# Optimization experiments

Hardware: AMD Instinct MI355X
Metric: run time of the kernel (lower is better)

The kernel has to match this reference:

```python
"""Interleaved hybrid decoder trunk: stick-breaking attention / chunked causal spatial-gating MLP,
each followed by a causal depthwise-conv gated FFN, DeepNorm post-LayerNorm residuals.

Inputs:  x (BATCH, SEQ, D_MODEL) float32 plus per-layer parameters (stacked by sub-layer type).
Output:  (BATCH, SEQ, D_MODEL).
Layer i uses token mixer (i mod 2): 0 = stick-breaking attention, 1 = chunked gMLP spatial gating.
"""
import jax, jax.numpy as jnp
from jax import lax

D_MODEL = 1024
BATCH = 32
SEQ = 2048
DEPTH = 4

N_MIXERS = 2
SB_HEADS = 16
SB_HEAD_DIM = D_MODEL // SB_HEADS
Q_BLOCK = 128
GMLP_WIDTH = 2 * D_MODEL
GMLP_GROUPS = 8
GMLP_CHUNK = 128
D_FF = ((8 * D_MODEL // 3 + 127) // 128) * 128
CONV_WIDTH = 3
LN_EPS = 1e-5
DEEPNORM_ALPHA = (2 * DEPTH) ** 0.25
DEEPNORM_BETA = (8 * DEPTH) ** -0.25
N_ATTN_LAYERS = (DEPTH + 1) // 2
N_GMLP_LAYERS = DEPTH // 2


def layer_norm(h, g, b):
    hf = h.astype(jnp.float32)
    mu = jnp.mean(hf, axis=-1, keepdims=True)
    var = jnp.mean(jnp.square(hf - mu), axis=-1, keepdims=True)
    y = (hf - mu) * lax.rsqrt(var + LN_EPS)
    return (y * g.astype(jnp.float32) + b.astype(jnp.float32)).astype(h.dtype)


def stick_breaking_attention(h, w_in, w_out):
    """h: (B,S,D). A[t,s] = beta_ts * prod_{s<j<t}(1-beta_tj), strictly causal, no positions."""
    B, S, _ = h.shape
    qkv = (h @ w_in).reshape(B, S, 3, SB_HEADS, SB_HEAD_DIM)
    q = jnp.transpose(qkv[:, :, 0], (0, 2, 1, 3))
    k = jnp.transpose(qkv[:, :, 1], (0, 2, 1, 3))
    v = jnp.transpose(qkv[:, :, 2], (0, 2, 1, 3))
    scale = SB_HEAD_DIM ** -0.5
    outs = []
    for blk in range(S // Q_BLOCK):
        q0 = blk * Q_BLOCK
        k_end = q0 + Q_BLOCK
        qb = q[:, :, q0:k_end]
        kb = k[:, :, :k_end]
        vb = v[:, :, :k_end]
        z = jnp.einsum('bhqd,bhkd->bhqk', qb, kb).astype(jnp.float32) * scale
        t_idx = q0 + jnp.arange(Q_BLOCK)[:, None]
        s_idx = jnp.arange(k_end)[None, :]
        causal = s_idx < t_idx
        log_beta = jax.nn.log_sigmoid(z)
        log_one_minus = jnp.where(causal, jax.nn.log_sigmoid(-z), 0.0)
        suffix = lax.cumsum(log_one_minus, axis=3, reverse=True) - log_one_minus
        a = jnp.where(causal, jnp.exp(log_beta + suffix), 0.0)
        outs.append(jnp.einsum('bhqk,bhkd->bhqd', a.astype(vb.dtype), vb))
    o = jnp.concatenate(outs, axis=2)
    o = jnp.transpose(o, (0, 2, 1, 3)).reshape(B, S, D_MODEL)
    return o @ w_out


def chunked_spatial_gating(h, w_in, ln_g, ln_b, w_s, b_s, w_out):
    """gMLP spatial gating within 128-position chunks, causal lower-triangular W_s per channel group."""
    B, S, _ = h.shape
    zz = jax.nn.gelu(h @ w_in)
    u, v = zz[..., :GMLP_WIDTH], zz[..., GMLP_WIDTH:]
    v = layer_norm(v, ln_g, ln_b)
    v = v.reshape(B, S // GMLP_CHUNK, GMLP_CHUNK, GMLP_GROUPS, GMLP_WIDTH // GMLP_GROUPS)
    tri = jnp.tril(jnp.ones((GMLP_CHUNK, GMLP_CHUNK), dtype=bool))
    w_causal = jnp.where(tri[None], w_s, 0.0).astype(v.dtype)
    s = jnp.einsum('gts,bnsgc->bntgc', w_causal, v)
    s = s + jnp.transpose(b_s, (1, 0))[None, None, :, :, None].astype(s.dtype)
    s = s.reshape(B, S, GMLP_WIDTH)
    return (u * s) @ w_out


def causal_depthwise_conv(a, w, b):
    """a: (B,S,C); w: (CONV_WIDTH,C); y[t] = sum_k w[k] * a[t-(CONV_WIDTH-1)+k] + b."""
    S = a.shape[1]
    pad = CONV_WIDTH - 1
    ap = jnp.pad(a, ((0, 0), (pad, 0), (0, 0)))
    y = b
    for tap in range(CONV_WIDTH):
        y = y + w[tap] * ap[:, tap:tap + S]
    return y


def conv_gated_ffn(h, w_up, conv_w, conv_b, w_down):
    a = h @ w_up
    a = causal_depthwise_conv(a, conv_w, conv_b)
    gate, val = a[..., :D_FF], a[..., D_FF:]
    return (jax.nn.silu(gate) * val) @ w_down


def setup_inputs(seed: int = 0) -> dict:
    key = jax.random.key(seed)
    ks = jax.random.split(key, 20)
    f32 = jnp.float32
    D, E, G, C, F = D_MODEL, GMLP_WIDTH, GMLP_GROUPS, GMLP_CHUNK, D_FF
    nrm = lambda k, shape, std: jax.random.normal(k, shape, f32) * std
    x = nrm(ks[0], (BATCH, SEQ, D), 1.0)
    attn_qk = nrm(ks[1], (N_ATTN_LAYERS, D, 2 * D), D ** -0.5)
    attn_v = nrm(ks[2], (N_ATTN_LAYERS, D, D), D ** -0.5 * DEEPNORM_BETA)
    attn_w_in = jnp.concatenate([attn_qk, attn_v], axis=-1)
    attn_w_out = nrm(ks[3], (N_ATTN_LAYERS, D, D), D ** -0.5 * DEEPNORM_BETA)
    gmlp_w_in = nrm(ks[4], (N_GMLP_LAYERS, D, 2 * E), D ** -0.5)
    gmlp_ln_g = 1.0 + nrm(ks[5], (N_GMLP_LAYERS, E), 0.02)
    gmlp_ln_b = nrm(ks[6], (N_GMLP_LAYERS, E), 0.02)
    gmlp_w_s = nrm(ks[7], (N_GMLP_LAYERS, G, C, C), C ** -0.5)
    gmlp_b_s = 1.0 + nrm(ks[8], (N_GMLP_LAYERS, G, C), 0.02)
    gmlp_w_out = nrm(ks[9], (N_GMLP_LAYERS, E, D), E ** -0.5 * DEEPNORM_BETA)
    ffn_w_up = nrm(ks[10], (DEPTH, D, 2 * F), D ** -0.5)
    ffn_conv_w = nrm(ks[11], (DEPTH, CONV_WIDTH, 2 * F), CONV_WIDTH ** -0.5)
    ffn_conv_b = nrm(ks[12], (DEPTH, 2 * F), 0.01)
    ffn_w_down = nrm(ks[13], (DEPTH, F, D), F ** -0.5 * DEEPNORM_BETA)
    ln_mix_g = 1.0 + nrm(ks[14], (DEPTH, D), 0.02)
    ln_mix_b = nrm(ks[15], (DEPTH, D), 0.02)
    ln_ffn_g = 1.0 + nrm(ks[16], (DEPTH, D), 0.02)
    ln_ffn_b = nrm(ks[17], (DEPTH, D), 0.02)
    return {"x": x, "attn_w_in": attn_w_in, "attn_w_out": attn_w_out,
            "gmlp_w_in": gmlp_w_in, "gmlp_ln_g": gmlp_ln_g, "gmlp_ln_b": gmlp_ln_b,
            "gmlp_w_s": gmlp_w_s, "gmlp_b_s": gmlp_b_s, "gmlp_w_out": gmlp_w_out,
            "ffn_w_up": ffn_w_up, "ffn_conv_w": ffn_conv_w, "ffn_conv_b": ffn_conv_b,
            "ffn_w_down": ffn_w_down, "ln_mix_g": ln_mix_g, "ln_mix_b": ln_mix_b,
            "ln_ffn_g": ln_ffn_g, "ln_ffn_b": ln_ffn_b}


def reference(x, attn_w_in, attn_w_out, gmlp_w_in, gmlp_ln_g, gmlp_ln_b, gmlp_w_s, gmlp_b_s,
              gmlp_w_out, ffn_w_up, ffn_conv_w, ffn_conv_b, ffn_w_down,
              ln_mix_g, ln_mix_b, ln_ffn_g, ln_ffn_b):
    h = x
    for i in range(DEPTH):
        j = i // N_MIXERS
        if i % N_MIXERS == 0:
            m = stick_breaking_attention(h, attn_w_in[j], attn_w_out[j])
        else:
            m = chunked_spatial_gating(h, gmlp_w_in[j], gmlp_ln_g[j], gmlp_ln_b[j],
                                       gmlp_w_s[j], gmlp_b_s[j], gmlp_w_out[j])
        h = layer_norm(DEEPNORM_ALPHA * h + m, ln_mix_g[i], ln_mix_b[i])
        f = conv_gated_ffn(h, ffn_w_up[i], ffn_conv_w[i], ffn_conv_b[i], ffn_w_down[i])
        h = layer_norm(DEEPNORM_ALPHA * h + f, ln_ffn_g[i], ln_ffn_b[i])
    return h
```

## Files before the change

kernel.hip:

```cpp
#include <hip/hip_runtime.h>
#include <hip/hip_cooperative_groups.h>
#include <cstdio>
#include <cstdint>
namespace cg = cooperative_groups;
__device__ __forceinline__ int opaque_tid() { int t = threadIdx.x; asm volatile("" : "+v"(t)); return t; }
namespace pg8 {
#define PG8_LAS __attribute__((address_space(3)))
typedef unsigned short bf16_t;
typedef short bf16x8 __attribute__((ext_vector_type(8)));
typedef float f32x4 __attribute__((ext_vector_type(4)));
typedef unsigned u32x4 __attribute__((ext_vector_type(4)));
constexpr int BM = 256, BK = 64, HALF = 128, HTB = HALF * BK * 2  , STAGE_BYTES = 8 * HTB, NXCD = 8, WGM = 8;

__host__ __device__ __forceinline__ int lds_byte(int r, int c) { const int st = (r >> 4) * 2 + (c >> 5), rr = r & 15, cc = c & 31, ob = rr * 64 + cc * 2; return st * 1024 + (ob ^ (((ob >> 9) & 1) << 5)); }
__host__ __device__ __forceinline__ void stage_rc(int b, int& R, int& C) { const int st = b / 1024, sb = b % 1024, swz = sb ^ (((sb >> 9) & 1) << 5); R = (st >> 1) * 16 + swz / 64; C = (st & 1) * 32 + (swz % 64) / 2; }
__host__ __device__ __forceinline__ int perm32(int rho) { const int n = rho >> 4, i = rho & 15; return 8 * (i >> 2) + 4 * n + (i & 3); }

struct Unit { int pm, pn; };
struct Gemm { const bf16_t* A; const bf16_t* Bt; int M, N, K; };

struct StaticOrder {
    int nM, nN, nwg, G, c, rev = 0;
    __host__ __device__ void init(int M, int N, int G_, int c_) { nM = M / BM; nN = N / BM; nwg = nM * nN; G = G_; c = c_; }
    __host__ __device__ bool next(int i, Unit& u) const {
// ... 49 lines not shown
                asm volatile("" ::: "memory"); }
    }
};

template <int CTRL> __device__ __forceinline__ float dpp_mov(float old, float src) {
    return __builtin_bit_cast(float, __builtin_amdgcn_update_dpp(__builtin_bit_cast(int, old), __builtin_bit_cast(int, src), CTRL, 0xf, 0xf, false));
}
struct SeqOrder {
    int G, c;
    __device__ bool next(int i, Unit& u) const { if (i >= 22) return false; int it, step;
        if (i < 16) { it = c + G * (i >> 3); step = i & 7; } else { const int v = 6 * c + (i - 16); it = 512 + (v >> 3); step = v & 7; }
        u.pn = it >> 5; u.pm = 8 * (it & 31) + step; return true; }
    __device__ __forceinline__ void a_ready(const Unit&) const {}
    __device__ __forceinline__ void done(const Unit&) const {}
};
struct EpiConv {
    static constexpr bool PERM = true, AFTER_DRAIN = false;
    bf16_t* O; const float* cw; const float* cb; PG8_LAS unsigned char* hl; int ldo, ncol2, nfeat; float* ht;
    __device__ __forceinline__ void operator()(const f32x4 (&acc)[2][2][4][2], const Unit& u, int wr, int wc, int fr, int fq) const {
        const int lcol = wc * 32 + 8 * fq;
        { const int t = opaque_tid();
          if (t < 256) { const int p = t >> 5, ch = t & 31, pp = p & 3; const float* src = (pp < 3 ? cw + pp * ncol2 : cb) + (p >> 2) * nfeat + 128 * u.pn + 4 * ch;
              *(PG8_LAS f32x4*)(hl + 10240 + (p * 128 + 4 * ch) * 4) = *(const f32x4*)src; } }
        float* const htu = ht + (size_t)(u.pm * 22 + u.pn) * 1024;
        if (fr >= 14) {
#pragma unroll
            for (int ai = 0; ai < 2; ++ai) { const int k = 2 * ai + wr;
                if (k < 3) { PG8_LAS unsigned char* hp = hl + k * 2048 + (fr - 14) * 1024 + lcol * 4;
#pragma unroll
                    for (int bj = 0; bj < 2; ++bj)
#pragma unroll
                        for (int n = 0; n < 2; ++n) *(PG8_LAS f32x4*)(hp + bj * 512 + n * 16) = acc[ai][bj][3][n]; }
                else {
#pragma unroll
                    for (int bj = 0; bj < 2; ++bj)
#pragma unroll
                        for (int n = 0; n < 2; ++n) *(f32x4*)(htu + (2 + fr - 14) * 256 + bj * 128 + lcol + 4 * n) = acc[ai][bj][3][n]; } }
        }
        if (wr == 0 && fr < 2) {
#pragma unroll
            for (int bj = 0; bj < 2; ++bj)
#pragma unroll
                for (int n = 0; n < 2; ++n) *(f32x4*)(htu + fr * 256 + bj * 128 + lcol + 4 * n) = acc[0][bj][0][n];
        }
        asm volatile("s_waitcnt lgkmcnt(0)" ::: "memory"); __builtin_amdgcn_s_barrier(); asm volatile("" ::: "memory");
#pragma unroll
        for (int n = 0; n < 2; ++n) {
            const int f = 128 * u.pn + lcol + 4 * n;
            PG8_LAS const float* const wl = (PG8_LAS const float*)(hl + 10240) + lcol + 4 * n;
            const f32x4 wg0 = *(PG8_LAS const f32x4*)(wl), wg1 = *(PG8_LAS const f32x4*)(wl + 128), wg2 = *(PG8_LAS const f32x4*)(wl + 256), bg = *(PG8_LAS const f32x4*)(wl + 384);
            const f32x4 wv0 = *(PG8_LAS const f32x4*)(wl + 512), wv1 = *(PG8_LAS const f32x4*)(wl + 640), wv2 = *(PG8_LAS const f32x4*)(wl + 768), bv = *(PG8_LAS const f32x4*)(wl + 896);
#pragma unroll
            for (int ai = 0; ai < 2; ++ai) {
                const int k = 2 * ai + wr;
                const int rslot = k > 0 ? k - 1 : 0;
                PG8_LAS const unsigned char* hp = hl + rslot * 2048 + (lcol + 4 * n) * 4;
                f32x4 hg2 = *(PG8_LAS const f32x4*)hp, hv2 = *(PG8_LAS const f32x4*)(hp + 512), hg1 = *(PG8_LAS const f32x4*)(hp + 1024), hv1 = *(PG8_LAS const f32x4*)(hp + 1536);
                if (k == 0) { hg2 = (f32x4){0.f, 0.f, 0.f, 0.f}; hv2 = hg2; hg1 = hg2; hv1 = hg2; }
#pragma unroll
                for (int m = 0; m < 4; ++m) {
                    float r[4];
#pragma unroll
                    for (int e = 0; e < 4; ++e) {
                        const float xg = acc[ai][0][m][n][e], xv = acc[ai][1][m][n][e];
                        float o1g, o2g, o1v, o2v;
                        if (m == 0) { o1g = hg1[e]; o2g = fr == 0 ? hg2[e] : hg1[e]; o1v = hv1[e]; o2v = fr == 0 ? hv2[e] : hv1[e]; }
                        else { const float pgv = acc[ai][0][m > 0 ? m - 1 : 0][n][e], pvv = acc[ai][1][m > 0 ? m - 1 : 0][n][e];
                            o1g = dpp_mov<0x121>(pgv, pgv); o2g = dpp_mov<0x122>(pgv, pgv); o1v = dpp_mov<0x121>(pvv, pvv); o2v = dpp_mov<0x122>(pvv, pvv); }
                        const float p1g = dpp_mov<0x111>(o1g, xg), p2g = dpp_mov<0x112>(o2g, xg), p1v = dpp_mov<0x111>(o1v, xv), p2v = dpp_mov<0x112>(o2v, xv);
                        const float yg = bg[e] + wg2[e] * xg + wg1[e] * p1g + wg0[e] * p2g;
                        const float yv = bv[e] + wv2[e] * xv + wv1[e] * p1v + wv0[e] * p2v;
                        r[e] = yg * __builtin_amdgcn_rcpf(1.0f + __builtin_amdgcn_exp2f(-1.4426950408889634f * yg)) * yv;
                    }
                    u32x2e w; w.x = cvt_pk_bf16(r[0], r[1]); w.y = cvt_pk_bf16(r[2], r[3]);
                    *(u32x2e*)(O + (size_t)(u.pm * BM + ai * HALF + wr * 64 + m * 16 + fr) * ldo + f) = w;
                }
            }
        }
    }
};

struct EpiResLn {
    static constexpr bool PERM = false, AFTER_DRAIN = false;
    const float* base; float* out; const float* pms; const float* pg; const float* pb; float* st; float* ms; const float* cg; const float* cbeta; bf16_t* hb; unsigned* gcnt; unsigned tgt0; int last; PG8_LAS unsigned char* xl; int rev;
    static constexpr int ldc = 1024; static constexpr float alpha = 1.681792830507429f, eps = 1e-5f;
    __device__ __forceinline__ void operator()(f32x4 (&acc)[2][2][4][2], const Unit& u, int wr, int wc, int fr, int fq) const {
        asm volatile("" : "+v"(fr), "+v"(fq));
        typedef float f32x2s __attribute__((ext_vector_type(2)));
        PG8_LAS float* const sl = (PG8_LAS float*)xl; PG8_LAS float* const gl = (PG8_LAS float*)(xl + 8192);
        const int col0 = u.pn * BM + wc * 32 + 4 * fq, lc0 = wc * 32 + 4 * fq;
        { const int t = opaque_tid();
          if (t < 256) { const int which = t >> 6, c4 = 4 * (t & 63); f32x4 v = (which & 1) ? (f32x4){0.f, 0.f, 0.f, 0.f} : (f32x4){1.f, 1.f, 1.f, 1.f};
              if (which >= 2) v = *(const f32x4*)((which == 2 ? cg : cbeta) + u.pn * BM + c4);
              else if (pms) v = *(const f32x4*)((which ? pb : pg) + u.pn * BM + c4);
              *(PG8_LAS f32x4*)(gl + which * 256 + c4) = v; } }
        float mu[8], rs[8];
#pragma unroll
        for (int i = 0; i < 8; ++i) { mu[i] = 0.f; rs[i] = 1.f;
            if (pms) { const f32x2s v = *(const f32x2s*)(pms + ((size_t)u.pm * BM + (i >> 2) * HALF + wr * 64 + (i & 3) * 16 + fr) * 2); mu[i] = v.x; rs[i] = v.y; } }
        f32x4 nb[4];
        { const size_t off = ((size_t)u.pm * BM + wr * 64 + fr) * ldc + col0;
#pragma unroll
          for (int q = 0; q < 4; ++q) nb[q] = *(const f32x4*)(base + off + (q >> 1) * HALF + (q & 1) * 16); }
        asm volatile("s_waitcnt lgkmcnt(0)" ::: "memory"); __builtin_amdgcn_s_barrier(); asm volatile("" ::: "memory");
#pragma unroll
        for (int i = 0; i < 8; ++i) { const int ai = i >> 2, m = i & 3; const int lrow = ai * HALF + wr * 64 + m * 16 + fr; const size_t off = ((size_t)u.pm * BM + lrow) * ldc + col0;
            f32x4 cur[4];
#pragma unroll
            for (int q = 0; q < 4; ++q) cur[q] = nb[q];
            if (i < 7) { const int lr2 = ((i + 1) >> 2) * HALF + wr * 64 + ((i + 1) & 3) * 16 + fr; const size_t off2 = ((size_t)u.pm * BM + lr2) * ldc + col0;
#pragma unroll
                for (int q = 0; q < 4; ++q) nb[q] = *(const f32x4*)(base + off2 + (q >> 1) * HALF + (q & 1) * 16); }
            asm volatile("" ::: "memory");
            float rsum = 0.f, rq = 0.f;
#pragma unroll
            for (int q = 0; q < 4; ++q) { const int bj = q >> 1, n = q & 1;
                const f32x4 g4 = *(PG8_LAS const f32x4*)(gl + lc0 + bj * HALF + n * 16), b4 = *(PG8_LAS const f32x4*)(gl + 256 + lc0 + bj * HALF + n * 16);
                const f32x4 h = (cur[q] - mu[i]) * rs[i] * g4 + b4;
                const f32x4 y = h * alpha + acc[ai][bj][m][n];
                acc[ai][bj][m][n] = y;
                if (!last) *(f32x4*)(out + off + bj * HALF + n * 16) = y;
                rsum += (y[0] + y[1]) + (y[2] + y[3]); rq += (y[0] * y[0] + y[1] * y[1]) + (y[2] * y[2] + y[3] * y[3]); }
            rsum += __shfl_xor(rsum, 16); rsum += __shfl_xor(rsum, 32); rq += __shfl_xor(rq, 16); rq += __shfl_xor(rq, 32);
            if (fq == 0) { sl[(lrow * 4 + wc) * 2] = rsum; sl[(lrow * 4 + wc) * 2 + 1] = rq; }
            asm volatile("" ::: "memory"); }
        asm volatile("s_waitcnt lgkmcnt(0)" ::: "memory"); __builtin_amdgcn_s_barrier(); asm volatile("" ::: "memory");
        const int t = opaque_tid();
        if (t < 256) { const f32x4 a = *(PG8_LAS const f32x4*)(sl + t * 8), b = *(PG8_LAS const f32x4*)(sl + t * 8 + 4);
            const float ssum = (a[0] + a[2]) + (b[0] + b[2]), ssq = (a[1] + a[3]) + (b[1] + b[3]);
            __hip_atomic_store((unsigned long long*)(st + ((size_t)u.pm * BM + t) * 8 + u.pn * 2), ((unsigned long long)__float_as_uint(ssq) << 32) | __float_as_uint(ssum), __ATOMIC_RELAXED, __HIP_MEMORY_SCOPE_AGENT); }
        asm volatile("s_waitcnt vmcnt(0) lgkmcnt(0)" ::: "memory"); __builtin_amdgcn_s_barrier(); asm volatile("" ::: "memory");
        if (t == 0) {
            unsigned* const ctr = gcnt + 64 * (blockIdx.x & 7); const unsigned target = tgt0 + 32u * (unsigned)((rev ? 3 - ((u.pm >> 3) & 3) : ((u.pm >> 3) & 3)) + 1);
            __hip_atomic_fetch_add(ctr, 1u, __ATOMIC_RELAXED, __HIP_MEMORY_SCOPE_AGENT);
            while (__hip_atomic_load(ctr, __ATOMIC_RELAXED, __HIP_MEMORY_SCOPE_AGENT) < target) __builtin_amdgcn_s_sleep(1);
        }
        __builtin_amdgcn_s_barrier(); asm volatile("" ::: "memory");
        if (t < 256) { const size_t row = (size_t)u.pm * BM + t;
            float s = 0.f, q = 0.f;
#pragma unroll
            for (int k4 = 0; k4 < 4; ++k4) { const unsigned long long w = __hip_atomic_load((const unsigned long long*)(st + row * 8 + 2 * k4), __ATOMIC_RELAXED, __HIP_MEMORY_SCOPE_AGENT);
                s += __uint_as_float((unsigned)w); q += __uint_as_float((unsigned)(w >> 32)); }
            const float mean = s * (1.f / 1024.f), rstd = 1.f / sqrtf(q * (1.f / 1024.f) - mean * mean + eps);
            *(PG8_LAS f32x2s*)(sl + 2 * t) = (f32x2s){mean, rstd};
            if (u.pn == 0) *(f32x2s*)(ms + row * 2) = (f32x2s){mean, rstd}; }
        asm volatile("s_waitcnt lgkmcnt(0)" ::: "memory"); __builtin_amdgcn_s_barrier(); asm volatile("" ::: "memory");
#pragma unroll
        for (int i = 0; i < 8; ++i) { const int ai = i >> 2, m = i & 3; const int lrow = ai * HALF + wr * 64 + m * 16 + fr; const size_t off = ((size_t)u.pm * BM + lrow) * ldc + col0;
            const f32x2s mr = *(PG8_LAS const f32x2s*)(sl + 2 * lrow);
#pragma unroll
            for (int q = 0; q < 4; ++q) { const int bj = q >> 1, n = q & 1;
                const f32x4 g4 = *(PG8_LAS const f32x4*)(gl + 512 + lc0 + bj * HALF + n * 16), b4 = *(PG8_LAS const f32x4*)(gl + 768 + lc0 + bj * HALF + n * 16);
                const f32x4 o = (acc[ai][bj][m][n] - mr.x) * mr.y * g4 + b4;
                if (last) *(f32x4*)(out + off + bj * HALF + n * 16) = o;
                else { u32x2e w; w.x = cvt_pk_bf16(o[0], o[1]); w.y = cvt_pk_bf16(o[2], o[3]); *(u32x2e*)(hb + off + bj * HALF + n * 16) = w; } }
            asm volatile("" ::: "memory"); }
    }
};

template <class Epi, class Sched, bool ALIGN_EPI = false, bool SP2 = false>
__device__ __forceinline__ void gemm_phase(PG8_LAS unsigned char* lds, const Gemm g, const Sched& S, const Epi& E) {
    const int tid = opaque_tid(), wid = __builtin_amdgcn_readfirstlane(tid >> 6), lane = tid & 63, wr = wid >> 2, wc = wid & 3, fr = lane & 15, fq = lane >> 4;
    const int K = g.K, nt = K / BK;
    unsigned voffA[2], voffB[2];
#pragma unroll
    for (int i = 0; i < 2; ++i) { int R, C; stage_rc(tid * 16 + i * 8192, R, C); const int Rb = Epi::PERM ? ((R & ~31) + perm32(R & 31)) : R;
        voffA[i] = (unsigned)(R * K + C) * 2u; voffB[i] = (unsigned)(Rb * K + C) * 2u; }
    const size_t kstep = (size_t)(BK * 2);
    const size_t hstep = (size_t)HALF * K * 2;
    const size_t tstep = 2 * hstep;
    const unsigned ldsw = (unsigned)wid * 1024u;
    const int aoff = lds_byte(wr * 64 + fr, fq * 8), boff = lds_byte(wc * 32 + fr, fq * 8);
#define PG8_SA(b, h) (((b) * 2 + (h)) * HTB)
#define PG8_SB(b, h) ((4 + (b) * 2 + (h)) * HTB)
#define PG8_STAGE(bufoff, gbase, voff) do { _Pragma("unroll") for (int _i = 0; _i < 2; ++_i) \
        __builtin_amdgcn_global_load_lds((const unsigned*)((const char*)(gbase) + (voff)[_i]), (PG8_LAS unsigned*)(lds + (bufoff) + ldsw + _i * 8192), 16, 0, 0); } while (0)
#define PG8_LDA(dst, b, h) do { _Pragma("unroll") for (int m = 0; m < 4; ++m) _Pragma("unroll") for (int k = 0; k < 2; ++k) dst[m][k] = *(const PG8_LAS bf16x8*)(lds + PG8_SA(b, h) + aoff + m * 2048 + k * 1024); } while (0)
#define PG8_LDB(dst, b, h) do { _Pragma("unroll") for (int n = 0; n < 2; ++n) _Pragma("unroll") for (int k = 0; k < 2; ++k) dst[n][k] = *(const PG8_LAS bf16x8*)(lds + PG8_SB(b, h) + boff + n * 2048 + k * 1024); } while (0)
#define PG8_MMA(ai, bj, At, Bt) do { __builtin_amdgcn_s_setprio(1); _Pragma("unroll") for (int m = 0; m < 4; ++m) _Pragma("unroll") for (int n = 0; n < 2; ++n) _Pragma("unroll") for (int k = 0; k < 2; ++k) \
        acc[ai][bj][m][n] = __builtin_amdgcn_mfma_f32_16x16x32_bf16(Bt[n][k], At[m][k], acc[ai][bj][m][n], 0, 0, 0); __builtin_amdgcn_s_setprio(0); } while (0)
#define PG8_WAIT_V(n) asm volatile("s_waitcnt vmcnt(" #n ")" ::: "memory")
#define PG8_WAIT_L(n) asm volatile("s_waitcnt lgkmcnt(" #n ")" ::: "memory")
#define PG8_BAR __builtin_amdgcn_s_barrier()
#define PG8_SCHED __builtin_amdgcn_sched_barrier(0)
    Unit cur, nxt; int ui = 0;
    if (!S.next(0, cur)) return;
    f32x4 acc[2][2][4][2];
#pragma unroll
    for (int a = 0; a < 2; ++a)
#pragma unroll
        for (int b = 0; b < 2; ++b)
#pragma unroll
            for (int m = 0; m < 4; ++m)
#pragma unroll
                for (int n = 0; n < 2; ++n) acc[a][b][m][n] = (f32x4){0.f, 0.f, 0.f, 0.f};
    bf16x8 At[4][2], B0[2][2], B1[2][2];
    const char* cA = (const char*)g.A + (size_t)cur.pm * tstep; const char* cB = (const char*)g.Bt + (size_t)cur.pn * tstep;
    S.a_ready(cur);
    if constexpr (SP2) {
        PG8_STAGE(PG8_SB(0, 0), cB, voffB); PG8_STAGE(PG8_SB(0, 1), cB + hstep, voffB); PG8_STAGE(PG8_SA(0, 0), cA, voffA); PG8_STAGE(PG8_SA(0, 1), cA + hstep, voffA);
        if (wr == 1) PG8_BAR;
        PG8_WAIT_V(2); PG8_BAR;
        PG8_STAGE(PG8_SB(1, 0), cB + kstep, voffB); PG8_STAGE(PG8_SA(1, 0), cA + kstep, voffA); PG8_STAGE(PG8_SB(1, 1), cB + hstep + kstep, voffB);
        PG8_WAIT_V(6); PG8_BAR;
    } else {
        PG8_STAGE(PG8_SB(0, 0), cB, voffB); PG8_STAGE(PG8_SA(0, 0), cA, voffA); PG8_STAGE(PG8_SB(0, 1), cB + hstep, voffB); PG8_STAGE(PG8_SA(0, 1), cA + hstep, voffA);
        if (wr == 1) PG8_BAR;
        PG8_WAIT_V(4); PG8_BAR;
        PG8_STAGE(PG8_SB(1, 0), cB + kstep, voffB); PG8_STAGE(PG8_SA(1, 0), cA + kstep, voffA); PG8_STAGE(PG8_SB(1, 1), cB + hstep + kstep, voffB);
        PG8_WAIT_V(6); PG8_BAR;
    }
    for (;;) {
        const bool has_next = S.next(ui + 1, nxt);
        const char* nA = has_next ? (const char*)g.A + (size_t)nxt.pm * tstep : cA; const char* nB = has_next ? (const char*)g.Bt + (size_t)nxt.pn * tstep : cB;
        for (int t = 0; t < nt; t += 2) {
            const bool last = (t == nt - 2);
            const char* a1 = cA + (size_t)(t + 1) * kstep;
            const char* a2 = last ? nA : cA + (size_t)(t + 2) * kstep; const char* b2 = last ? nB : cB + (size_t)(t + 2) * kstep;
            const char* a3 = a2 + kstep; const char* b3 = b2 + kstep;
            if (last && has_next) S.a_ready(nxt);
            if constexpr (SP2) {
            PG8_LDB(B0, 0, 0); PG8_LDB(B1, 0, 1); PG8_SCHED; PG8_LDA(At, 0, 0); PG8_STAGE(PG8_SA(1, 1), a1 + hstep, voffA);
            PG8_WAIT_V(8); PG8_WAIT_L(0); PG8_BAR; PG8_MMA(0, 0, At, B0); PG8_MMA(0, 1, At, B1); PG8_BAR; PG8_SCHED;
            PG8_LDA(At, 0, 1); PG8_STAGE(PG8_SB(0, 0), b2, voffB); PG8_STAGE(PG8_SB(0, 1), b2 + hstep, voffB); PG8_STAGE(PG8_SA(0, 0), a2, voffA);
            PG8_WAIT_V(8); PG8_WAIT_L(0); PG8_BAR; PG8_MMA(1, 0, At, B0); PG8_MMA(1, 1, At, B1); PG8_BAR; PG8_SCHED;
            PG8_LDB(B0, 1, 0); PG8_LDB(B1, 1, 1); PG8_SCHED; PG8_LDA(At, 1, 0); PG8_STAGE(PG8_SA(0, 1), a2 + hstep, voffA);
            PG8_WAIT_V(8); PG8_WAIT_L(0); PG8_BAR; PG8_MMA(0, 0, At, B0); PG8_MMA(0, 1, At, B1); PG8_BAR; PG8_SCHED;
            PG8_LDA(At, 1, 1); PG8_STAGE(PG8_SB(1, 0), b3, voffB); PG8_STAGE(PG8_SB(1, 1), b3 + hstep, voffB); PG8_STAGE(PG8_SA(1, 0), a3, voffA);
            PG8_WAIT_V(8); PG8_WAIT_L(0); PG8_BAR; PG8_MMA(1, 0, At, B0); PG8_MMA(1, 1, At, B1); PG8_BAR; PG8_SCHED;
            } else {
            PG8_LDB(B0, 0, 0); PG8_SCHED; PG8_LDA(At, 0, 0); PG8_STAGE(PG8_SA(1, 1), a1 + hstep, voffA);
            PG8_WAIT_L(8); PG8_BAR; PG8_WAIT_L(0); PG8_MMA(0, 0, At, B0); PG8_BAR; PG8_SCHED;
            PG8_LDB(B1, 0, 1); PG8_STAGE(PG8_SB(0, 0), b2, voffB);
            PG8_BAR; PG8_WAIT_L(0); PG8_MMA(0, 1, At, B1); PG8_BAR;
            PG8_LDA(At, 0, 1); PG8_STAGE(PG8_SA(0, 0), a2, voffA);
            PG8_BAR; PG8_WAIT_L(0); PG8_MMA(1, 0, At, B0); PG8_BAR; PG8_SCHED;
            PG8_STAGE(PG8_SB(0, 1), b2 + hstep, voffB);
            PG8_WAIT_V(6); PG8_BAR; PG8_MMA(1, 1, At, B1); PG8_BAR;
// ... 287 lines not shown
            for (int a = 0; a < 4; ++a)
#pragma unroll
                for (int b2 = 0; b2 < 4; ++b2) acc[a][b2] = (f32x4){0.f, 0.f, 0.f, 0.f};
#pragma unroll
            for (int ks = 0; ks < 4; ++ks) {
                if (32 * ks <= 64 * wr + 63) {
                    bf16x8 X[4], Y[4];
#pragma unroll
                    for (int tb = 0; tb < 4; ++tb) { LAS const unsigned char* wp = wl + (64 * wr + 16 * tb + fr) * 272 + (32 * ks + 4 * kg) * 2;
                        const u32x2 a = *(LAS const u32x2*)wp, b2 = *(LAS const u32x2*)(wp + 32); const u32x4 w = (u32x4){a.x, a.y, b2.x, b2.y}; Y[tb] = __builtin_bit_cast(bf16x8, w); }
#pragma unroll
                    for (int cb = 0; cb < 4; ++cb) { LAS const unsigned char* xa = lds + (32 * ks + 4 * kg + (fr >> 2)) * 544 + (64 * wc + 16 * cb + 4 * (fr & 3)) * 2;
                        const s16x4 lo = vtr(xa), hi4 = vtr(xa + 16 * 544);
                        X[cb] = (bf16x8){lo[0], lo[1], lo[2], lo[3], hi4[0], hi4[1], hi4[2], hi4[3]}; }
#pragma unroll
                    for (int tb = 0; tb < 4; ++tb)
#pragma unroll
                        for (int cb = 0; cb < 4; ++cb) acc[tb][cb] = __builtin_amdgcn_mfma_f32_16x16x32_bf16(X[cb], Y[tb], acc[tb][cb], 0, 0, 0);
                }
            }
#pragma unroll
            for (int tb = 0; tb < 4; ++tb) { const int t = 64 * wr + 16 * tb + fr; const float bsv = bs[g * GC + t];
#pragma unroll
                for (int cb = 0; cb < 4; ++cb) { const int c = g * 256 + 64 * wc + 16 * cb + 4 * kg;
                    const u32x2 u = uu[tb][cb];
                    u32x2 o; o.x = pk2(bflo(u.x) * (acc[tb][cb][0] + bsv), bfhi(u.x) * (acc[tb][cb][1] + bsv)); o.y = pk2(bflo(u.y) * (acc[tb][cb][2] + bsv), bfhi(u.y) * (acc[tb][cb][3] + bsv));
                    *(u32x2*)(GT + (row0 + t) * GW + c) = o; } }
        }
    }
}

#ifndef PROBE
#define PROBE 0
#endif
#ifndef G2_REV
#define G2_REV 1
#endif
__device__ __forceinline__ void gbar(unsigned* ctr, unsigned target) {
    asm volatile("s_waitcnt vmcnt(0)" ::: "memory");
    __syncthreads();
    if (threadIdx.x == 0) {
        __builtin_amdgcn_fence(__ATOMIC_RELEASE, "agent");
        asm volatile("s_waitcnt vmcnt(0)" ::: "memory");
        __hip_atomic_fetch_add(ctr, 1u, __ATOMIC_RELAXED, __HIP_MEMORY_SCOPE_AGENT);
        while (__hip_atomic_load(ctr, __ATOMIC_RELAXED, __HIP_MEMORY_SCOPE_AGENT) < target) __builtin_amdgcn_s_sleep(1);
        __builtin_amdgcn_fence(__ATOMIC_ACQUIRE, "agent");
        asm volatile("s_waitcnt vmcnt(0)" ::: "memory");
    }
    __syncthreads();
}
#define GSYNC() do { bar_target += (unsigned)G; gbar(bar_ctr, bar_target); if (PROBE == 7) { bar_target += (unsigned)G; gbar(bar_ctr, bar_target); } } while (0)
__global__ void __launch_bounds__(512, 2) fwd_kernel(Args args) {
    extern __shared__ __attribute__((aligned(16))) unsigned char lds_raw[];
    cg::grid_group grid = cg::this_grid();
    LAS unsigned char* lds = (LAS unsigned char*)lds_raw;
    const int G = gridDim.x, cu = blockIdx.x, ngw = G * 8;
    unsigned char* ws = args.ws;
    const float* x = args.in[0];
    float* out = args.out;
    bf16* HB = (bf16*)(ws + WS_HB);
    unsigned* bar_ctr = (unsigned*)(ws + WS_CTL); unsigned bar_target = 0u;
    if (cu == 0 && threadIdx.x < 8) __hip_atomic_store((unsigned*)(ws + WS_CTL + 8192) + 64 * threadIdx.x, 0u, __ATOMIC_RELAXED, __HIP_MEMORY_SCOPE_AGENT);
    if (cu == 0 && threadIdx.x == 0) __hip_atomic_store(bar_ctr, 0u, __ATOMIC_RELAXED, __HIP_MEMORY_SCOPE_AGENT);

    for (int rep = 0; rep < (PROBE == 8 ? 2 : 1); ++rep) {
        const int tid = opaque_tid(), lane = tid & 63, wave = __builtin_amdgcn_readfirstlane(tid >> 6), gw = cu * 8 + wave;
        LAS float* scr = (LAS float*)(lds + wave * 16384);
        for (int mat = 0; mat < 16; ++mat) {
            const float* W; bf16* WT; int K, N, perm = 0;
            if (mat < 2)       { W = args.in[1] + (size_t)mat * DM * 3072;        WT = (bf16*)(ws + WS_ATTN_IN) + (size_t)mat * 3072 * DM;        K = DM; N = 3072; }
            else if (mat < 4)  { W = args.in[2] + (size_t)(mat - 2) * DM * DM;    WT = (bf16*)(ws + WS_ATTN_OUT) + (size_t)(mat - 2) * DM * DM;   K = DM; N = DM; }
            else if (mat < 6)  { W = args.in[3] + (size_t)(mat - 4) * DM * 4096;  WT = (bf16*)(ws + WS_GMLP_IN) + (size_t)(mat - 4) * 4096 * DM;  K = DM; N = 4096; }
            else if (mat < 8)  { W = args.in[8] + (size_t)(mat - 6) * GW * DM;    WT = (bf16*)(ws + WS_GMLP_OUT) + (size_t)(mat - 6) * DM * GW;   K = GW; N = DM; }
            else if (mat < 12) { W = args.in[9] + (size_t)(mat - 8) * DM * FF2;   WT = (bf16*)(ws + WS_FFN_UP) + (size_t)(mat - 8) * FF2 * DM;    K = DM; N = FF2; perm = 1; }
            else               { W = args.in[12] + (size_t)(mat - 12) * FF * DM;  WT = (bf16*)(ws + WS_FFN_DOWN) + (size_t)(mat - 12) * DM * FF;  K = FF; N = DM; }
            const int nitems = (K / 64) * (N / 32);
            for (int it = gw; it < nitems; it += ngw) transpose_item(W, K, N, WT, perm, scr, it, lane);
        }
        { const float* wsrc = args.in[6]; bf16* wd = (bf16*)(ws + WS_WS);
          for (int i = cu * 512 + tid; i < 2 * GG * GC * GC; i += G * 512) { const int s = i & 127, t = (i >> 7) & 127; const float v = (s <= t) ? wsrc[i] : 0.f; wd[i] = (bf16)(pk2(v, v) & 0xffffu); } }
        for (int m = gw; m < NTOK; m += ngw) {
            const f32x4* xr = (const f32x4*)(x + (size_t)m * DM) + lane; u32x2* o8 = (u32x2*)(HB + (size_t)m * DM) + lane;
#pragma unroll
            for (int j = 0; j < 4; ++j) { const f32x4 v = xr[64 * j]; u32x2 w; w.x = pk2(v.x, v.y); w.y = pk2(v.z, v.w); o8[64 * j] = w; }
        }
    }
    grid.sync();

    int dir = 0;
    for (int layer = 0; layer < DEPTH; ++layer) {
        const int j = layer >> 1, mixer = layer & 1;
        for (int step = 0; step < 2; ++step) {
            if (step == 0) {
                pg8::Gemm g; pg8::EpiBf16 E;
                if (mixer == 0) { g = pg8::Gemm{HB, (const bf16*)(ws + WS_ATTN_IN) + (size_t)j * 3072 * DM, NTOK, 3072, DM};
                    E = pg8::EpiBf16{(bf16*)(ws + WS_Q), DM, 0, DM, (size_t)NTOK * DM, 0.125f}; }
                else { g = pg8::Gemm{HB, (const bf16*)(ws + WS_GMLP_IN) + (size_t)j * 4096 * DM, NTOK, 4096, DM};
                    E = pg8::EpiBf16{(bf16*)(ws + WS_ZZ), 4096, 1, 0, 0, 1.f}; }
                pg8::StaticOrder S; S.rev = dir; dir ^= 1; S.init(g.M, g.N, G, cu);
                for (int rep = 0; rep < (PROBE == 1 ? 2 : 1); ++rep)
                pg8::gemm_phase<pg8::EpiBf16, pg8::StaticOrder, true, true>(lds, g, S, E);
            } else {
                pg8::Gemm g{HB, (const bf16*)(ws + WS_FFN_UP) + (size_t)layer * FF2 * DM, NTOK, FF2, DM};
                pg8::EpiConv E{(bf16*)(ws + WS_G), args.in[10] + (size_t)layer * 3 * FF2, args.in[11] + (size_t)layer * FF2, lds + 131072, FF, FF2, FF, (float*)(ws + WS_HT)};
                pg8::StaticOrder S; S.rev = dir; dir ^= 1; S.init(g.M, g.N, G, cu);
                for (int rep = 0; rep < (PROBE == 4 ? 2 : 1); ++rep)
                pg8::gemm_phase<pg8::EpiConv, pg8::StaticOrder, true, true>(lds, g, S, E);
                GSYNC();
                ffn_fix_phase((const float*)(ws + WS_HT), (bf16*)(ws + WS_G), args.in[10] + (size_t)layer * 3 * FF2, args.in[11] + (size_t)layer * FF2, cu, G, opaque_tid());
            }
            GSYNC();
            if (step == 0) {
                for (int rep = 0; rep < (((PROBE == 2 && mixer == 0) || (PROBE == 3 && mixer == 1)) ? 2 : 1); ++rep)
                if (mixer == 0) attn_phase(lds, (const bf16*)(ws + WS_Q), (const bf16*)(ws + WS_K), (const bf16*)(ws + WS_V), (bf16*)(ws + WS_O), cu, G, dir);
                else spatial_phase(lds, (const bf16*)(ws + WS_ZZ), (bf16*)(ws + WS_GT), (const bf16*)(ws + WS_WS) + (size_t)j * GG * GC * GC, args.in[7] + j * GG * GC, args.in[4] + j * GW, args.in[5] + j * GW, cu, G, dir); dir ^= 1;
                GSYNC();
            }
            const int lnidx = 2 * layer + step;
            {
                pg8::Gemm g;
                if (step == 0 && mixer == 0) g = pg8::Gemm{(const bf16*)(ws + WS_O), (const bf16*)(ws + WS_ATTN_OUT) + (size_t)j * DM * DM, NTOK, DM, DM};
                else if (step == 0) g = pg8::Gemm{(const bf16*)(ws + WS_GT), (const bf16*)(ws + WS_GMLP_OUT) + (size_t)j * DM * GW, NTOK, DM, GW};
                else g = pg8::Gemm{(const bf16*)(ws + WS_G), (const bf16*)(ws + WS_FFN_DOWN) + (size_t)layer * DM * FF, NTOK, DM, FF};
                const int pl = (lnidx - 1) >> 1;
                const float* pgam = lnidx == 0 ? nullptr : (((lnidx - 1) & 1) ? args.in[15] : args.in[13]) + pl * DM;
                const float* pbet = lnidx == 0 ? nullptr : (((lnidx - 1) & 1) ? args.in[16] : args.in[14]) + pl * DM;
                const float* cgam = (step == 0 ? args.in[13] : args.in[15]) + layer * DM;
                const float* cbet = (step == 0 ? args.in[14] : args.in[16]) + layer * DM;
                pg8::EpiResLn E{lnidx == 0 ? x : out, out, lnidx == 0 ? nullptr : (const float*)(ws + WS_MS) + (size_t)((lnidx & 1) ^ 1) * NTOK * 2, pgam, pbet, (float*)(ws + WS_ST),
                                (float*)(ws + WS_MS) + (size_t)(lnidx & 1) * NTOK * 2, cgam, cbet, HB, (unsigned*)(ws + WS_CTL + 8192), 128u * (unsigned)lnidx, lnidx == 2 * DEPTH - 1 ? 1 : 0, lds + 131072, dir};
                pg8::StaticOrder S; S.rev = dir; dir ^= 1; S.init(g.M, g.N, G, cu);
                if (PROBE == 9) { pg8::EpiBf16 E0{(bf16*)(ws + WS_R + (step == 1 ? 512 * MiB : 0)), DM, 0, 0, 0, 1.f};
                    pg8::gemm_phase<pg8::EpiBf16, pg8::StaticOrder, true, true>(lds, g, S, E0); }
                pg8::gemm_phase<pg8::EpiResLn, pg8::StaticOrder, true, true>(lds, g, S, E);
            }
            if (lnidx != 2 * DEPTH - 1) GSYNC();
        }
    }
}

extern "C" void kernel_launch(void* const* d_in, const int* in_sizes, int n_in, void* d_out, int out_size, void* d_ws, size_t ws_size, hipStream_t stream) {
    static int grid = 0;
    if (grid == 0) {
        if (n_in != 17 || out_size != NTOK * DM || ws_size < WS_END) { fprintf(stderr, "kernel_launch: unexpected shapes (n_in %d, out %d, ws %zu)\n", n_in, out_size, ws_size); grid = -1; return; }
        int dev = 0, cus = 0, per_cu = 0;
        hipGetDevice(&dev);
        hipDeviceGetAttribute(&cus, hipDeviceAttributeMultiprocessorCount, dev);
        if (hipFuncSetAttribute((const void*)fwd_kernel, hipFuncAttributeMaxDynamicSharedMemorySize, LDS_BYTES) != hipSuccess) { fprintf(stderr, "kernel_launch: hipFuncSetAttribute failed\n"); grid = -1; return; }
        if (hipOccupancyMaxActiveBlocksPerMultiprocessor(&per_cu, (const void*)fwd_kernel, 512, LDS_BYTES) != hipSuccess || per_cu < 1) { fprintf(stderr, "kernel_launch: occupancy query says %d\n", per_cu); per_cu = 1; }
        (void)hipGetLastError();
        grid = cus * per_cu;
        fprintf(stderr, "kernel_launch: grid %d (cus %d x %d)\n", grid, cus, per_cu);
        if (grid != 256) { fprintf(stderr, "kernel_launch: the fused LayerNorm epilogue's group barrier is laid out for a 256-workgroup grid; nothing launched\n"); grid = -1; return; }
    }
    if (grid < 0) return;
    Args a{};
    for (int i = 0; i < 17; ++i) a.in[i] = (const float*)d_in[i];
    a.out = (float*)d_out; a.ws = (unsigned char*)d_ws;
    void* kargs[] = {&a};
    hipError_t e = hipLaunchCooperativeKernel((const void*)fwd_kernel, dim3(grid), dim3(512), kargs, LDS_BYTES, stream);
    if (e != hipSuccess) fprintf(stderr, "cooperative launch failed: %s (grid %d)\n", hipGetErrorString(e), grid);
}
```

Baseline: 9.408 ms.

## Store residual stream as fp16 post-LN output instead of fp32 pre-LN values

The residual epilogue used to write the fp32 pre-norm sum and re-normalize it in the next layer using saved mean/rstd. Now it writes the already normalized hidden state as fp16 into the output buffer (plus the bf16 copy), and the next epilogue reads that 16-bit value directly. The final layer reads the bf16 copy instead. This halves residual read traffic and drops the fp32 store, the mean/rstd store and the per-row re-normalization, at the cost of lower precision in the residual path and reuse of the output buffer as fp16 scratch.

```diff
diff --git a/kernel.hip b/kernel.hip
--- a/kernel.hip
+++ b/kernel.hip
@@ -155,44 +155,39 @@
 
 struct EpiResLn {
     static constexpr bool PERM = false, AFTER_DRAIN = false;
-    const float* base; float* out; const float* pms; const float* pg; const float* pb; float* st; float* ms; const float* cg; const float* cbeta; bf16_t* hb; unsigned* gcnt; unsigned tgt0; int last; PG8_LAS unsigned char* xl; int rev;
+    const unsigned short* base16; int isbf; float* out; float* st; const float* cg; const float* cbeta; bf16_t* hb; unsigned short* hf; unsigned* gcnt; unsigned tgt0; int last; PG8_LAS unsigned char* xl; int rev;
     static constexpr int ldc = 1024; static constexpr float alpha = 1.681792830507429f, eps = 1e-5f;
+    typedef _Float16 h16x2 __attribute__((ext_vector_type(2)));
+    __device__ __forceinline__ f32x4 dec(u32x2e w) const {
+        if (isbf) return (f32x4){__uint_as_float(w.x << 16), __uint_as_float(w.x & 0xffff0000u), __uint_as_float(w.y << 16), __uint_as_float(w.y & 0xffff0000u)};
+        const float f0 = (float)__builtin_bit_cast(_Float16, (unsigned short)(w.x & 0xffffu)), f1 = (float)__builtin_bit_cast(_Float16, (unsigned short)(w.x >> 16));
+        const float f2 = (float)__builtin_bit_cast(_Float16, (unsigned short)(w.y & 0xffffu)), f3 = (float)__builtin_bit_cast(_Float16, (unsigned short)(w.y >> 16));
+        return (f32x4){f0, f1, f2, f3}; }
     __device__ __forceinline__ void operator()(f32x4 (&acc)[2][2][4][2], const Unit& u, int wr, int wc, int fr, int fq) const {
         asm volatile("" : "+v"(fr), "+v"(fq));
         typedef float f32x2s __attribute__((ext_vector_type(2)));
         PG8_LAS float* const sl = (PG8_LAS float*)xl; PG8_LAS float* const gl = (PG8_LAS float*)(xl + 8192);
         const int col0 = u.pn * BM + wc * 32 + 4 * fq, lc0 = wc * 32 + 4 * fq;
         { const int t = opaque_tid();
-          if (t < 256) { const int which = t >> 6, c4 = 4 * (t & 63); f32x4 v = (which & 1) ? (f32x4){0.f, 0.f, 0.f, 0.f} : (f32x4){1.f, 1.f, 1.f, 1.f};
-              if (which >= 2) v = *(const f32x4*)((which == 2 ? cg : cbeta) + u.pn * BM + c4);
-              else if (pms) v = *(const f32x4*)((which ? pb : pg) + u.pn * BM + c4);
-              *(PG8_LAS f32x4*)(gl + which * 256 + c4) = v; } }
-        float mu[8], rs[8];
-#pragma unroll
-        for (int i = 0; i < 8; ++i) { mu[i] = 0.f; rs[i] = 1.f;
-            if (pms) { const f32x2s v = *(const f32x2s*)(pms + ((size_t)u.pm * BM + (i >> 2) * HALF + wr * 64 + (i & 3) * 16 + fr) * 2); mu[i] = v.x; rs[i] = v.y; } }
-        f32x4 nb[4];
+          if (t < 128) { const int which = t >> 6, c4 = 4 * (t & 63); *(PG8_LAS f32x4*)(gl + which * 256 + c4) = *(const f32x4*)((which ? cbeta : cg) + u.pn * BM + c4); } }
+        u32x2e nb[4];
         { const size_t off = ((size_t)u.pm * BM + wr * 64 + fr) * ldc + col0;
 #pragma unroll
-          for (int q = 0; q < 4; ++q) nb[q] = *(const f32x4*)(base + off + (q >> 1) * HALF + (q & 1) * 16); }
-        asm volatile("s_waitcnt lgkmcnt(0)" ::: "memory"); __builtin_amdgcn_s_barrier(); asm volatile("" ::: "memory");
-#pragma unroll
-        for (int i = 0; i < 8; ++i) { const int ai = i >> 2, m = i & 3; const int lrow = ai * HALF + wr * 64 + m * 16 + fr; const size_t off = ((size_t)u.pm * BM + lrow) * ldc + col0;
-            f32x4 cur[4];
+          for (int q = 0; q < 4; ++q) nb[q] = *(const u32x2e*)(base16 + off + (q >> 1) * HALF + (q & 1) * 16); }
+#pragma unroll
+        for (int i = 0; i < 8; ++i) { const int ai = i >> 2, m = i & 3; const int lrow = ai * HALF + wr * 64 + m * 16 + fr;
+            u32x2e cur[4];
 #pragma unroll
             for (int q = 0; q < 4; ++q) cur[q] = nb[q];
             if (i < 7) { const int lr2 = ((i + 1) >> 2) * HALF + wr * 64 + ((i + 1) & 3) * 16 + fr; const size_t off2 = ((size_t)u.pm * BM + lr2) * ldc + col0;
 #pragma unroll
-                for (int q = 0; q < 4; ++q) nb[q] = *(const f32x4*)(base + off2 + (q >> 1) * HALF + (q & 1) * 16); }
+                for (int q = 0; q < 4; ++q) nb[q] = *(const u32x2e*)(base16 + off2 + (q >> 1) * HALF + (q & 1) * 16); }
             asm volatile("" ::: "memory");
             float rsum = 0.f, rq = 0.f;
 #pragma unroll
             for (int q = 0; q < 4; ++q) { const int bj = q >> 1, n = q & 1;
-                const f32x4 g4 = *(PG8_LAS const f32x4*)(gl + lc0 + bj * HALF + n * 16), b4 = *(PG8_LAS const f32x4*)(gl + 256 + lc0 + bj * HALF + n * 16);
-                const f32x4 h = (cur[q] - mu[i]) * rs[i] * g4 + b4;
-                const f32x4 y = h * alpha + acc[ai][bj][m][n];
+                const f32x4 y = dec(cur[q]) * alpha + acc[ai][bj][m][n];
                 acc[ai][bj][m][n] = y;
-                if (!last) *(f32x4*)(out + off + bj * HALF + n * 16) = y;
                 rsum += (y[0] + y[1]) + (y[2] + y[3]); rq += (y[0] * y[0] + y[1] * y[1]) + (y[2] * y[2] + y[3] * y[3]); }
             rsum += __shfl_xor(rsum, 16); rsum += __shfl_xor(rsum, 32); rq += __shfl_xor(rq, 16); rq += __shfl_xor(rq, 32);
             if (fq == 0) { sl[(lrow * 4 + wc) * 2] = rsum; sl[(lrow * 4 + wc) * 2 + 1] = rq; }
@@ -215,18 +210,19 @@
             for (int k4 = 0; k4 < 4; ++k4) { const unsigned long long w = __hip_atomic_load((const unsigned long long*)(st + row * 8 + 2 * k4), __ATOMIC_RELAXED, __HIP_MEMORY_SCOPE_AGENT);
                 s += __uint_as_float((unsigned)w); q += __uint_as_float((unsigned)(w >> 32)); }
             const float mean = s * (1.f / 1024.f), rstd = 1.f / sqrtf(q * (1.f / 1024.f) - mean * mean + eps);
-            *(PG8_LAS f32x2s*)(sl + 2 * t) = (f32x2s){mean, rstd};
-            if (u.pn == 0) *(f32x2s*)(ms + row * 2) = (f32x2s){mean, rstd}; }
+            *(PG8_LAS f32x2s*)(sl + 2 * t) = (f32x2s){mean, rstd}; }
         asm volatile("s_waitcnt lgkmcnt(0)" ::: "memory"); __builtin_amdgcn_s_barrier(); asm volatile("" ::: "memory");
 #pragma unroll
         for (int i = 0; i < 8; ++i) { const int ai = i >> 2, m = i & 3; const int lrow = ai * HALF + wr * 64 + m * 16 + fr; const size_t off = ((size_t)u.pm * BM + lrow) * ldc + col0;
             const f32x2s mr = *(PG8_LAS const f32x2s*)(sl + 2 * lrow);
 #pragma unroll
             for (int q = 0; q < 4; ++q) { const int bj = q >> 1, n = q & 1;
-                const f32x4 g4 = *(PG8_LAS const f32x4*)(gl + 512 + lc0 + bj * HALF + n * 16), b4 = *(PG8_LAS const f32x4*)(gl + 768 + lc0 + bj * HALF + n * 16);
+                const f32x4 g4 = *(PG8_LAS const f32x4*)(gl + lc0 + bj * HALF + n * 16), b4 = *(PG8_LAS const f32x4*)(gl + 256 + lc0 + bj * HALF + n * 16);
                 const f32x4 o = (acc[ai][bj][m][n] - mr.x) * mr.y * g4 + b4;
                 if (last) *(f32x4*)(out + off + bj * HALF + n * 16) = o;
-                else { u32x2e w; w.x = cvt_pk_bf16(o[0], o[1]); w.y = cvt_pk_bf16(o[2], o[3]); *(u32x2e*)(hb + off + bj * HALF + n * 16) = w; } }
+                else { u32x2e w; w.x = cvt_pk_bf16(o[0], o[1]); w.y = cvt_pk_bf16(o[2], o[3]); *(u32x2e*)(hb + off + bj * HALF + n * 16) = w;
+                    const h16x2 ha = {(_Float16)o[0], (_Float16)o[1]}, hc = {(_Float16)o[2], (_Float16)o[3]};
+                    u32x2e w2; w2.x = __builtin_bit_cast(unsigned, ha); w2.y = __builtin_bit_cast(unsigned, hc); *(u32x2e*)(hf + off + bj * HALF + n * 16) = w2; } }
             asm volatile("" ::: "memory"); }
     }
 };
@@ -680,7 +676,9 @@
         for (int m = gw; m < NTOK; m += ngw) {
             const f32x4* xr = (const f32x4*)(x + (size_t)m * DM) + lane; u32x2* o8 = (u32x2*)(HB + (size_t)m * DM) + lane;
 #pragma unroll
-            for (int j = 0; j < 4; ++j) { const f32x4 v = xr[64 * j]; u32x2 w; w.x = pk2(v.x, v.y); w.y = pk2(v.z, v.w); o8[64 * j] = w; }
+            for (int j = 0; j < 4; ++j) { const f32x4 v = xr[64 * j]; u32x2 w; w.x = pk2(v.x, v.y); w.y = pk2(v.z, v.w); o8[64 * j] = w;
+                typedef _Float16 h16x2 __attribute__((ext_vector_type(2))); const h16x2 ha = {(_Float16)v.x, (_Float16)v.y}, hc = {(_Float16)v.z, (_Float16)v.w};
+                u32x2 w2; w2.x = __builtin_bit_cast(unsigned, ha); w2.y = __builtin_bit_cast(unsigned, hc); ((u32x2*)((unsigned short*)out + (size_t)m * DM) + lane)[64 * j] = w2; }
         }
     }
     grid.sync();
@@ -725,8 +723,9 @@
                 const float* pbet = lnidx == 0 ? nullptr : (((lnidx - 1) & 1) ? args.in[16] : args.in[14]) + pl * DM;
                 const float* cgam = (step == 0 ? args.in[13] : args.in[15]) + layer * DM;
                 const float* cbet = (step == 0 ? args.in[14] : args.in[16]) + layer * DM;
-                pg8::EpiResLn E{lnidx == 0 ? x : out, out, lnidx == 0 ? nullptr : (const float*)(ws + WS_MS) + (size_t)((lnidx & 1) ^ 1) * NTOK * 2, pgam, pbet, (float*)(ws + WS_ST),
-                                (float*)(ws + WS_MS) + (size_t)(lnidx & 1) * NTOK * 2, cgam, cbet, HB, (unsigned*)(ws + WS_CTL + 8192), 128u * (unsigned)lnidx, lnidx == 2 * DEPTH - 1 ? 1 : 0, lds + 131072, dir};
+                const bool lastln = lnidx == 2 * DEPTH - 1;
+                pg8::EpiResLn E{lastln ? (const unsigned short*)HB : (const unsigned short*)out, lastln ? 1 : 0, out, (float*)(ws + WS_ST), cgam, cbet, HB, (unsigned short*)out,
+                                (unsigned*)(ws + WS_CTL + 8192), 128u * (unsigned)lnidx, lastln ? 1 : 0, lds + 131072, dir};
                 pg8::StaticOrder S; S.rev = dir; dir ^= 1; S.init(g.M, g.N, G, cu);
                 if (PROBE == 9) { pg8::EpiBf16 E0{(bf16*)(ws + WS_R + (step == 1 ? 512 * MiB : 0)), DM, 0, 0, 0, 1.f};
                     pg8::gemm_phase<pg8::EpiBf16, pg8::StaticOrder, true, true>(lds, g, S, E0); }
```

After: 9.118 ms (median of 2 runs). -3.1%, faster.
